# Kernel tuning notes

Hardware: AMD Instinct MI355X
Metric: run time of the kernel (lower is better)

## Reference

```python
"""Hybrid bidirectional encoder trunk with parallel head groups (Hymba-style).

Two request groups share the same parameter arrays:
  x_prompt (BATCH, SEQ, D_MODEL), p_prompt (DEPTH, BATCH, SEQ, PLE_DIM) -> y_prompt (BATCH, SEQ, D_MODEL)
  x_sample (DEC_BATCH, DEC_SEQ, D_MODEL), p_sample (DEPTH, DEC_BATCH, DEC_SEQ, PLE_DIM) -> y_sample (DEC_BATCH, DEC_SEQ, D_MODEL)
Each layer: RMSNorm -> one combined input projection whose columns are partitioned among three mixers
(windowed GQA with per-head sink and shared T5 relative bias; short gated convolution; bidirectional RG-LRU),
each branch multiplied by its own SiLU gate path, concatenated -> one output projection -> residual add;
then a sigmoid-gated per-layer input embedding is added to the residual. Final RMSNorm.
"""
import math
import jax, jax.numpy as jnp
from jax import lax
import numpy as np

D_MODEL = 2048
BATCH = 2
SEQ = 8192
DEPTH = 2
DEC_BATCH = 8
DEC_SEQ = 2048

N_HEADS = 8
N_KV_HEADS = 2
HEAD_DIM = 128
Q_GROUP = N_HEADS // N_KV_HEADS
ATTN_WIDTH = N_HEADS * HEAD_DIM
KV_WIDTH = N_KV_HEADS * HEAD_DIM
WINDOW = 128
BLOCK = 128
N_BUCKETS = 32
MAX_DISTANCE = 128
CONV_WIDTH = D_MODEL // 4
CONV_K = 3
LRU_WIDTH = D_MODEL // 4
LRU_HEADS = 4
LRU_BLOCK = LRU_WIDTH // LRU_HEADS
LRU_CONV_K = 4
LRU_C = 8.0
MIX_WIDTH = ATTN_WIDTH + CONV_WIDTH + LRU_WIDTH
IN_SPLITS = (ATTN_WIDTH, KV_WIDTH, KV_WIDTH, ATTN_WIDTH,
             CONV_WIDTH, CONV_WIDTH, CONV_WIDTH, CONV_WIDTH,
             LRU_WIDTH, LRU_WIDTH)
IN_WIDTH = sum(IN_SPLITS)
PLE_DIM = 256
NORM_EPS = 1e-6
NEG_INF = -1e30


def _rmsnorm(x, g):
    x32 = x.astype(jnp.float32)
    y = x32 * lax.rsqrt(jnp.mean(x32 * x32, axis=-1, keepdims=True) + NORM_EPS)
    return (y * g.astype(jnp.float32)).astype(x.dtype)


def _t5_bucket(rel):
    half = N_BUCKETS // 2
    max_exact = half // 2
    ret = jnp.where(rel > 0, half, 0).astype(jnp.int32)
    n = jnp.abs(rel)
    nf = jnp.maximum(n, 1).astype(jnp.float32)
    large = max_exact + (jnp.log(nf / max_exact) / math.log(MAX_DISTANCE / max_exact)
                         * (half - max_exact)).astype(jnp.int32)
    large = jnp.minimum(large, half - 1)
    return ret + jnp.where(n < max_exact, n, large)


def _depthwise_conv(x, w, pad):
    c = x.shape[-1]
    return lax.conv_general_dilated(
        x, w[:, None, :].astype(x.dtype), window_strides=(1,), padding=[pad],
        dimension_numbers=('NWC', 'WIO', 'NWC'), feature_group_count=c)


def _windowed_gqa(q, k, v, rel_table, sink):
    b, s = q.shape[0], q.shape[1]
    nb = s // BLOCK
    qb = q.reshape(b, nb, BLOCK, N_KV_HEADS, Q_GROUP, HEAD_DIM)

    def band(t):
        tp = jnp.pad(t, ((0, 0), (BLOCK, BLOCK), (0, 0)))
        tp = tp.reshape(b, nb + 2, BLOCK, N_KV_HEADS, HEAD_DIM)
        return jnp.concatenate([tp[:, :-2], tp[:, 1:-1], tp[:, 2:]], axis=2)

    kb, vb = band(k), band(v)
    scores = jnp.einsum('bnqkgd,bnckd->bnkgqc', qb, kb).astype(jnp.float32) * (HEAD_DIM ** -0.5)
    q_off = jnp.arange(BLOCK, dtype=jnp.int32)[:, None]
    c_off = jnp.arange(3 * BLOCK, dtype=jnp.int32)[None, :]
    rel = c_off - BLOCK - q_off
    bias = rel_table.astype(jnp.float32)[_t5_bucket(rel)]
    bias = jnp.transpose(bias, (2, 0, 1)).reshape(N_KV_HEADS, Q_GROUP, BLOCK, 3 * BLOCK)
    key_pos = jnp.arange(nb, dtype=jnp.int32)[:, None] * BLOCK - BLOCK + c_off
    valid = (jnp.abs(rel) <= WINDOW)[None] & ((key_pos >= 0) & (key_pos < s))[:, None, :]
    scores = jnp.where(valid[None, :, None, None], scores + bias, NEG_INF)
    sink32 = sink.astype(jnp.float32).reshape(N_KV_HEADS, Q_GROUP, 1, 1)
    m = jnp.maximum(jnp.max(scores, axis=-1, keepdims=True), sink32)
    e = jnp.exp(scores - m)
    den = jnp.sum(e, axis=-1, keepdims=True) + jnp.exp(sink32 - m)
    probs = (e / den).astype(v.dtype)
    out = jnp.einsum('bnkgqc,bnckd->bnqkgd', probs, vb)
    return out.reshape(b, s, ATTN_WIDTH)


def _lin_combine(left, right):
    a_l, b_l = left
    a_r, b_r = right
    return a_l * a_r, a_r * b_l + b_r


def _rglru_direction(x, conv_w, conv_b, w_a, b_a, w_i, b_i, lam, pad, reverse):
    b, s = x.shape[0], x.shape[1]
    xc = _depthwise_conv(x, conv_w, pad) + conv_b.astype(x.dtype)
    xh = xc.reshape(b, s, LRU_HEADS, LRU_BLOCK)
    r = jax.nn.sigmoid(jnp.einsum('bshi,hij->bshj', xh, w_a).reshape(b, s, LRU_WIDTH).astype(jnp.float32)
                       + b_a.astype(jnp.float32))
    i = jax.nn.sigmoid(jnp.einsum('bshi,hij->bshj', xh, w_i).reshape(b, s, LRU_WIDTH).astype(jnp.float32)
                       + b_i.astype(jnp.float32))
    log_a = -LRU_C * r * jax.nn.softplus(-lam.astype(jnp.float32))
    a = jnp.exp(log_a)
    u = jnp.sqrt(-jnp.expm1(2.0 * log_a)) * (i * xc.astype(jnp.float32))
    _, hs = lax.associative_scan(_lin_combine, (a, u), reverse=reverse, axis=1)
    return hs


def _layer(h, p, norm_g, w_in, w_out, rel_table, sink, conv_w, lru_conv_w, lru_conv_b,
           lru_w_a, lru_b_a, lru_w_i, lru_b_i, lru_L, ple_norm, ple_w_gate, ple_w_proj):
    u = _rmsnorm(h, norm_g)
    z = jnp.einsum('bsd,de->bse', u, w_in)
    idx = np.cumsum(IN_SPLITS)[:-1].tolist()
    q, k, v, g_attn, c_b, c_c, c_x, g_conv, x_lru, g_lru = jnp.split(z, idx, axis=-1)
    y_attn = _windowed_gqa(q, k, v, rel_table, sink) * jax.nn.silu(g_attn)
    y_conv = c_b * _depthwise_conv(c_c * c_x, conv_w, (1, 1)) * jax.nn.silu(g_conv)
    y_fwd = _rglru_direction(x_lru, lru_conv_w[0], lru_conv_b[0], lru_w_a[0], lru_b_a[0],
                             lru_w_i[0], lru_b_i[0], lru_L[0], (LRU_CONV_K - 1, 0), False)
    y_bwd = _rglru_direction(x_lru, lru_conv_w[1], lru_conv_b[1], lru_w_a[1], lru_b_a[1],
                             lru_w_i[1], lru_b_i[1], lru_L[1], (0, LRU_CONV_K - 1), True)
    y_lru = (y_fwd + y_bwd).astype(h.dtype) * jax.nn.silu(g_lru)
    mix = jnp.concatenate([y_attn, y_conv, y_lru], axis=-1)
    h = h + jnp.einsum('bse,ed->bsd', mix, w_out)
    gate = jax.nn.sigmoid(jnp.einsum('bsd,de->bse', _rmsnorm(h, ple_norm), ple_w_gate))
    return h + gate * jnp.einsum('bsp,pd->bsd', p, ple_w_proj)


def _trunk(x, p, norm_mix, w_in, w_out, rel_bias, attn_sink, conv_w, lru_conv_w, lru_conv_b,
           lru_w_a, lru_b_a, lru_w_i, lru_b_i, lru_L, ple_norm, ple_w_gate, ple_w_proj, final_norm):
    h = x
    for l in range(DEPTH):
        h = _layer(h, p[l], norm_mix[l], w_in[l], w_out[l], rel_bias, attn_sink[l], conv_w[l],
                   lru_conv_w[l], lru_conv_b[l], lru_w_a[l], lru_b_a[l], lru_w_i[l], lru_b_i[l],
                   lru_L[l], ple_norm[l], ple_w_gate[l], ple_w_proj[l])
    return _rmsnorm(h, final_norm)


def setup_inputs(seed: int = 0) -> dict:
    key = jax.random.key(seed)
    ks = jax.random.split(key, 24)
    f32 = jnp.float32

    def nrm(k, shape, scale):
        return scale * jax.random.normal(k, shape, f32)

    a0 = jax.random.uniform(ks[16], (DEPTH, 2, LRU_WIDTH), f32, 0.9, 0.999)
    s0 = a0 ** (1.0 / LRU_C)
    lru_L = jnp.log(s0) - jnp.log1p(-s0)
    return {
        'x_prompt': nrm(ks[0], (BATCH, SEQ, D_MODEL), 1.0),
        'x_sample': nrm(ks[1], (DEC_BATCH, DEC_SEQ, D_MODEL), 1.0),
        'p_prompt': nrm(ks[2], (DEPTH, BATCH, SEQ, PLE_DIM), 1.0),
        'p_sample': nrm(ks[3], (DEPTH, DEC_BATCH, DEC_SEQ, PLE_DIM), 1.0),
        'norm_mix': 1.0 + nrm(ks[4], (DEPTH, D_MODEL), 0.02),
        'w_in': nrm(ks[5], (DEPTH, D_MODEL, IN_WIDTH), D_MODEL ** -0.5),
        'w_out': nrm(ks[6], (DEPTH, MIX_WIDTH, D_MODEL), MIX_WIDTH ** -0.5),
        'rel_bias': nrm(ks[7], (N_BUCKETS, N_HEADS), 0.5),
        'attn_sink': nrm(ks[8], (DEPTH, N_HEADS), 0.5),
        'conv_w': nrm(ks[9], (DEPTH, CONV_K, CONV_WIDTH), CONV_K ** -0.5),
        'lru_conv_w': nrm(ks[10], (DEPTH, 2, LRU_CONV_K, LRU_WIDTH), LRU_CONV_K ** -0.5),
        'lru_conv_b': nrm(ks[11], (DEPTH, 2, LRU_WIDTH), 0.02),
        'lru_w_a': nrm(ks[12], (DEPTH, 2, LRU_HEADS, LRU_BLOCK, LRU_BLOCK), LRU_BLOCK ** -0.5),
        'lru_b_a': nrm(ks[13], (DEPTH, 2, LRU_WIDTH), 0.1),
        'lru_w_i': nrm(ks[14], (DEPTH, 2, LRU_HEADS, LRU_BLOCK, LRU_BLOCK), LRU_BLOCK ** -0.5),
        'lru_b_i': nrm(ks[15], (DEPTH, 2, LRU_WIDTH), 0.1),
        'lru_L': lru_L,
        'ple_norm': 1.0 + nrm(ks[17], (DEPTH, D_MODEL), 0.02),
        'ple_w_gate': nrm(ks[18], (DEPTH, D_MODEL, D_MODEL), D_MODEL ** -0.5),
        'ple_w_proj': nrm(ks[19], (DEPTH, PLE_DIM, D_MODEL), PLE_DIM ** -0.5),
        'final_norm': 1.0 + nrm(ks[20], (D_MODEL,), 0.02),
    }


def reference(x_prompt, x_sample, p_prompt, p_sample, norm_mix, w_in, w_out, rel_bias, attn_sink,
              conv_w, lru_conv_w, lru_conv_b, lru_w_a, lru_b_a, lru_w_i, lru_b_i, lru_L,
              ple_norm, ple_w_gate, ple_w_proj, final_norm):
    y_prompt = _trunk(x_prompt, p_prompt, norm_mix, w_in, w_out, rel_bias, attn_sink, conv_w,
                      lru_conv_w, lru_conv_b, lru_w_a, lru_b_a, lru_w_i, lru_b_i, lru_L,
                      ple_norm, ple_w_gate, ple_w_proj, final_norm)
    y_sample = _trunk(x_sample, p_sample, norm_mix, w_in, w_out, rel_bias, attn_sink, conv_w,
                      lru_conv_w, lru_conv_b, lru_w_a, lru_b_a, lru_w_i, lru_b_i, lru_L,
                      ple_norm, ple_w_gate, ple_w_proj, final_norm)
    return (y_prompt, y_sample)
```

## Files before the change

### kernel.hip

```cpp
#include <hip/hip_runtime.h>
#include <hip/hip_cooperative_groups.h>
#include <cstdio>
#include <cstdint>
namespace cg = cooperative_groups;
namespace pg8 {
#define PG8_LAS __attribute__((address_space(3)))
typedef unsigned short bf16_t;
typedef short bf16x8 __attribute__((ext_vector_type(8)));
typedef float f32x4 __attribute__((ext_vector_type(4)));
typedef unsigned u32x4 __attribute__((ext_vector_type(4)));
constexpr int BM = 256, BK = 64, HALF = 128, HTB = HALF * BK * 2  , STAGE_BYTES = 8 * HTB, NXCD = 8, WGM = 8;

__host__ __device__ __forceinline__ int lds_byte(int r, int c) { const int st = (r >> 4) * 2 + (c >> 5), rr = r & 15, cc = c & 31, ob = rr * 64 + cc * 2; return st * 1024 + (ob ^ (((ob >> 9) & 1) << 5)); }
__host__ __device__ __forceinline__ void stage_rc(int b, int& R, int& C) { const int st = b / 1024, sb = b % 1024, swz = sb ^ (((sb >> 9) & 1) << 5); R = (st >> 1) * 16 + swz / 64; C = (st & 1) * 32 + (swz % 64) / 2; }
__host__ __device__ __forceinline__ int perm32(int rho) { const int n = rho >> 4, i = rho & 15; return 8 * (i >> 2) + 4 * n + (i & 3); }

struct Unit { int pm, pn; };
struct Gemm { const bf16_t* A; const bf16_t* Bt; int M, N, K; };

struct StaticOrder {
    int nM, nN, nwg, G, c;
    __host__ __device__ void init(int M, int N, int G_, int c_) { nM = M / BM; nN = N / BM; nwg = nM * nN; G = G_; c = c_; }
    __host__ __device__ bool next(int i, Unit& u) const {
        const long L = (long)i * G + c; if (L >= nwg) return false;
// ... 171 lines not shown
            }
        }
        if constexpr (ALIGN_EPI) { if (wr == 0) PG8_BAR; }
        if constexpr (!Epi::AFTER_DRAIN) { E(acc, cur, wr, wc, fr, fq); S.done(cur); }
        if (!has_next) break;
#pragma unroll
        for (int a = 0; a < 2; ++a)
#pragma unroll
            for (int b = 0; b < 2; ++b)
#pragma unroll
                for (int m = 0; m < 4; ++m)
#pragma unroll
                    for (int n = 0; n < 2; ++n) acc[a][b][m][n] = (f32x4){0.f, 0.f, 0.f, 0.f};
        cur = nxt; cA = nA; cB = nB; ++ui;
        if constexpr (ALIGN_EPI) { if (wr == 1) PG8_BAR; }
    }
    PG8_WAIT_V(0);
    if constexpr (!ALIGN_EPI) { if (wr == 0) PG8_BAR; }
    PG8_BAR;
    if constexpr (Epi::AFTER_DRAIN) { E.fused(acc, cur, wr, wc, fr, fq, lds, wid, lane); S.done(cur); }
#undef PG8_SA
#undef PG8_SB
#undef PG8_STAGE
#undef PG8_LDA
#undef PG8_LDB
#undef PG8_MMA
#undef PG8_WAIT_V
#undef PG8_WAIT_L
#undef PG8_BAR
#undef PG8_SCHED
}
}
#define LAS __attribute__((address_space(3)))
typedef unsigned short bf16;
typedef unsigned v4u __attribute__((ext_vector_type(4)));
typedef unsigned v2u __attribute__((ext_vector_type(2)));
typedef float v2f __attribute__((ext_vector_type(2)));
typedef float f32x4 __attribute__((ext_vector_type(4)));
typedef float f32x16 __attribute__((ext_vector_type(16)));
typedef short bf16x8 __attribute__((ext_vector_type(8)));
typedef short s16x4 __attribute__((ext_vector_type(4)));
constexpr int MTOK = 32768, DMOD = 2048, NZ = 5632, PLE = 256, NCHUNK = MTOK / 128;
constexpr int ZQ = 0, ZK = 1024, ZV = 1280, ZGA = 1536, ZCB = 2560, ZCC = 3072, ZCX = 3584, ZGC = 4096, ZXL = 4608, ZGL = 5120;
constexpr float LOG2E = 1.4426950408889634f;
constexpr int NWAVES = 8, NTHR = 512;
constexpr int LDS_BYTES = 147456;
constexpr size_t MiB = 1u << 20;
constexpr size_t WS_SSQ = 0;
constexpr size_t WS_AGG = 1 * MiB;
constexpr size_t WS_WL = 3 * MiB;
constexpr size_t WS_WPROJ = 4 * MiB;
constexpr size_t WS_CTL = 6 * MiB, CTL_BYTES = 16384;
constexpr size_t WS_WIN = 8 * MiB;
constexpr size_t WS_WOUT = 52 * MiB;
constexpr size_t WS_WGATE = 68 * MiB;
constexpr size_t WS_PB = 84 * MiB;
constexpr size_t WS_HBA = 116 * MiB;
constexpr size_t WS_HBB = 244 * MiB;
constexpr size_t WS_MIX = 372 * MiB;
constexpr size_t WS_PP = 500 * MiB;
constexpr size_t WS_Z = 628 * MiB;
constexpr size_t WS_END = 980 * MiB;

struct Params {
    const float *x_prompt, *x_sample, *p_prompt, *p_sample, *norm_mix, *w_in, *w_out, *rel_bias, *attn_sink, *conv_w, *lru_conv_w, *lru_conv_b,
                *lru_w_a, *lru_b_a, *lru_w_i, *lru_b_i, *lru_L, *ple_norm, *ple_w_gate, *ple_w_proj, *final_norm;
    float* out; unsigned char* ws;
};

__device__ __forceinline__ unsigned f2bf(float f) { unsigned u = __builtin_bit_cast(unsigned, f); return (u + 0x7fffu + ((u >> 16) & 1u)) >> 16; }
__device__ __forceinline__ unsigned pk2(float lo, float hi) { unsigned r; asm("v_cvt_pk_bf16_f32 %0, %1, %2" : "=v"(r) : "v"(lo), "v"(hi)); return r; }
__device__ __forceinline__ float bflo(unsigned w) { return __builtin_bit_cast(float, w << 16); }
__device__ __forceinline__ float bfhi(unsigned w) { return __builtin_bit_cast(float, w & 0xffff0000u); }
__device__ __forceinline__ float bf1(bf16 v) { return __builtin_bit_cast(float, (unsigned)v << 16); }
__device__ __forceinline__ float sigm(float x) { return __builtin_amdgcn_rcpf(1.f + __expf(-x)); }
__device__ __forceinline__ float silu(float x) { return x * sigm(x); }
__device__ __forceinline__ float wave_sum(float v) {
#pragma unroll
    for (int o = 1; o < 64; o <<= 1) v += __shfl_xor(v, o);
    return v;
}
__device__ __forceinline__ void seq_of_chunk(int c, int& s0, int& ns) { if (c < 128) { s0 = c & ~63; ns = 64; } else { s0 = c & ~15; ns = 16; } }

__device__ __forceinline__ void transpose_item(const float* W, int K, int N, bf16* WT, const float* kscale, LAS float* scr, int item, int lane) {
    const int nblk = N / 32, kb = item / nblk, nb = item % nblk, k0 = 64 * kb, n0 = 32 * nb;
#pragma unroll 8
    for (int i = 0; i < 32; ++i) { const int kk = 2 * i + (lane >> 5); float v = W[(size_t)(k0 + kk) * N + n0 + (lane & 31)]; if (kscale) v *= kscale[k0 + kk]; scr[kk * 33 + (lane & 31)] = v; }
    asm volatile("s_waitcnt lgkmcnt(0)" ::: "memory");
    const int c = lane & 7;
#pragma unroll
    for (int j = 0; j < 4; ++j) { const int n = (lane >> 3) + 8 * j; const LAS float* s = scr + (8 * c) * 33 + n;
        v4u o; o.x = pk2(s[0 * 33], s[1 * 33]); o.y = pk2(s[2 * 33], s[3 * 33]); o.z = pk2(s[4 * 33], s[5 * 33]); o.w = pk2(s[6 * 33], s[7 * 33]);
        *(v4u*)(WT + (size_t)(n0 + n) * K + k0 + 8 * c) = o; }
    asm volatile("s_waitcnt lgkmcnt(0)" ::: "memory");
}

__device__ __forceinline__ void p0_prologue(const Params& P, LAS unsigned char* lds, int tid, int G) {
    asm volatile("" : "+v"(tid));
    const int lane = tid & 63, wave = tid >> 6;
    const int gw = blockIdx.x * NWAVES + wave, NGW = G * NWAVES;
    const long gt = (long)blockIdx.x * NTHR + tid, NGT = (long)G * NTHR;
    unsigned char* ws = P.ws;
    { float* ssq = (float*)(ws + WS_SSQ); for (long i = gt; i < 4L * MTOK; i += NGT) ssq[MTOK + i] = 0.f; }
    LAS float* scr = (LAS float*)(lds + wave * 16384);
    constexpr int I_IN = (DMOD / 64) * (NZ / 32), I_SQ = (DMOD / 64) * (DMOD / 32), I_PR = (PLE / 64) * (DMOD / 32), I_L1 = (128 / 64) * (128 / 32), I_L = 16 * I_L1;
    constexpr int I_LAYER = I_IN + 2 * I_SQ + I_PR + I_L;
    for (int it = gw; it < 2 * I_LAYER; it += NGW) {
        const int l = it / I_LAYER; int r = it % I_LAYER;
        if (r < I_IN) { transpose_item(P.w_in + (size_t)l * DMOD * NZ, DMOD, NZ, (bf16*)(ws + WS_WIN) + (size_t)l * NZ * DMOD, P.norm_mix + l * DMOD, scr, r, lane); continue; } r -= I_IN;
        if (r < I_SQ) { transpose_item(P.w_out + (size_t)l * DMOD * DMOD, DMOD, DMOD, (bf16*)(ws + WS_WOUT) + (size_t)l * DMOD * DMOD, nullptr, scr, r, lane); continue; } r -= I_SQ;
        if (r < I_SQ) { transpose_item(P.ple_w_gate + (size_t)l * DMOD * DMOD, DMOD, DMOD, (bf16*)(ws + WS_WGATE) + (size_t)l * DMOD * DMOD, P.ple_norm + l * DMOD, scr, r, lane); continue; } r -= I_SQ;
        if (r < I_PR) { transpose_item(P.ple_w_proj + (size_t)l * PLE * DMOD, PLE, DMOD, (bf16*)(ws + WS_WPROJ) + (size_t)l * DMOD * PLE, nullptr, scr, r, lane); continue; } r -= I_PR;
        { const int mat = r / I_L1, sub = r % I_L1;
          const int dir = mat >> 3, which = (mat >> 2) & 1, h = mat & 3;
          const float* src = (which ? P.lru_w_i : P.lru_w_a) + ((size_t)((l * 2 + dir) * 4 + h)) * 128 * 128;
          bf16* dst = (bf16*)(ws + WS_WL) + ((size_t)(((l * 2 + dir) * 2 + which) * 4 + h)) * 128 * 128;
          transpose_item(src, 128, 128, dst, nullptr, scr, sub, lane); }
    }
    { bf16* hbA = (bf16*)(ws + WS_HBA); float* ssq = (float*)(ws + WS_SSQ);
      for (int row = gw; row < MTOK; row += NGW) {
          const float* xr = (row < 16384 ? P.x_prompt + (size_t)row * DMOD : P.x_sample + (size_t)(row - 16384) * DMOD);
          float s = 0.f;
#pragma unroll
          for (int j = 0; j < 8; ++j) { const f32x4 v = *(const f32x4*)(xr + 4 * lane + 256 * j); s += v[0] * v[0] + v[1] * v[1] + v[2] * v[2] + v[3] * v[3];
              v2u o; o.x = pk2(v[0], v[1]); o.y = pk2(v[2], v[3]); *(v2u*)(hbA + (size_t)row * DMOD + 4 * lane + 256 * j) = o; }
          s = wave_sum(s); if (lane == 0) ssq[row] = s; } }
    { bf16* pb = (bf16*)(ws + WS_PB);
      for (long i = gt; i < 2L * MTOK * PLE / 4; i += NGT) { const long e = i * 4; const int l = (int)(e / ((long)MTOK * PLE)); const long r = e % ((long)MTOK * PLE);
          const float* src = (r < 16384L * PLE) ? P.p_prompt + (size_t)l * 16384 * PLE + r : P.p_sample + (size_t)l * 16384 * PLE + (r - 16384L * PLE);
          const f32x4 v = *(const f32x4*)src; v2u o; o.x = pk2(v[0], v[1]); o.y = pk2(v[2], v[3]); *(v2u*)(pb + e) = o; } }
}

__device__ __forceinline__ int t5_bucket(int rel) {
    const int n = rel < 0 ? -rel : rel;
    int b = n < 8 ? n : 8 + (n >= 12) + (n >= 16) + (n >= 23) + (n >= 32) + (n >= 46) + (n >= 64) + (n >= 91);
    return b + (rel > 0 ? 16 : 0);
}
constexpr int AT_KP = 272, AT_VP = 320, AT_KB = 64 * AT_KP, AT_VB = 64 * AT_VP, AT_V0 = 2 * AT_KB, AT_TAB = AT_V0 + 2 * AT_VB, AT_TW = 384;

__device__ __forceinline__ void attn_build_tab(LAS unsigned char* lds, const float* rel_bias, int tid) {
    asm volatile("" : "+v"(tid));
    LAS float* tab = (LAS float*)(lds + AT_TAB);
    for (int i = tid; i < 8 * AT_TW; i += NTHR) { const int hd = i / AT_TW, rel = i % AT_TW - 192;
        tab[i] = (rel >= -128 && rel <= 128) ? rel_bias[t5_bucket(rel) * 8 + hd] * LOG2E : -1.0e30f; }
}

__device__ __forceinline__ void attn_item(LAS unsigned char* lds, int item, const bf16* z, bf16* mix, const float* sink, int tid) {
    asm volatile("" : "+v"(tid));
    const int c = item >> 2, kvh = (item >> 1) & 1, qhalf = item & 1;
    int s0, ns; seq_of_chunk(c, s0, ns);
    const int w = tid >> 6, lane = tid & 63, ql = lane & 31, h = lane >> 5;
    const int head = kvh * 4 + (w >> 1);
    const int tb = c * 128, tq = tb + qhalf * 64 + (w & 1) * 32 + ql;
    const int seq_lo = s0 * 128, seq_hi = (s0 + ns) * 128, kwin0 = tb - 128 + qhalf * 64;
    int j_lo = 0, j_hi = 4;
    while (kwin0 + 64 * j_lo < seq_lo) ++j_lo;
    while (kwin0 + 64 * j_hi + 64 > seq_hi) --j_hi;
    bf16x8 qf[8];
    { const bf16* qp = z + (size_t)tq * NZ + ZQ + head * 128 + 8 * h;
#pragma unroll
      for (int ks = 0; ks < 8; ++ks) qf[ks] = *(const bf16x8*)(qp + 16 * ks); }
    float m = sink[head] * LOG2E, lsum = (h == 0) ? 1.f : 0.f;
    f32x16 O[4];
#pragma unroll
    for (int dt = 0; dt < 4; ++dt)
#pragma unroll
        for (int i = 0; i < 16; ++i) O[dt][i] = 0.f;
    const LAS float* tabh = (const LAS float*)(lds + AT_TAB) + head * AT_TW;
    const float c1 = 0.08838834764831845f * LOG2E;
    v4u stg[4];
    const int pkey = tid >> 4, pc = tid & 15;
    auto prefetch = [&](int j) {
        const bf16* base = z + (size_t)(kwin0 + 64 * j + pkey) * NZ + kvh * 128 + pc * 8;
        stg[0] = *(const v4u*)(base + ZK); stg[1] = *(const v4u*)(base + ZK + (size_t)32 * NZ);
        stg[2] = *(const v4u*)(base + ZV); stg[3] = *(const v4u*)(base + ZV + (size_t)32 * NZ);
    };
    prefetch(j_lo);
    const int g4 = lane >> 4, q4 = (lane & 15) >> 2, p4 = lane & 3;
    for (int j = j_lo; j <= j_hi; ++j) {
        LAS unsigned char* Kb = lds + (j & 1) * AT_KB; LAS unsigned char* Vb = lds + AT_V0 + (j & 1) * AT_VB;
        *(LAS v4u*)(Kb + pkey * AT_KP + pc * 16) = stg[0]; *(LAS v4u*)(Kb + (pkey + 32) * AT_KP + pc * 16) = stg[1];
        *(LAS v4u*)(Vb + pkey * AT_VP + pc * 16) = stg[2]; *(LAS v4u*)(Vb + (pkey + 32) * AT_VP + pc * 16) = stg[3];
        if (j < j_hi) prefetch(j + 1);
        __syncthreads();
        f32x16 s[2];
#pragma unroll
        for (int kt = 0; kt < 2; ++kt) {
#pragma unroll
            for (int i = 0; i < 16; ++i) s[kt][i] = 0.f;
#pragma unroll
            for (int ks = 0; ks < 8; ++ks) { const bf16x8 kf = *(const LAS bf16x8*)(Kb + (kt * 32 + ql) * AT_KP + (16 * ks + 8 * h) * 2);
                s[kt] = __builtin_amdgcn_mfma_f32_32x32x16_bf16(kf, qf[ks], s[kt], 0, 0, 0); }
        }
        float mx = -3.0e38f;
#pragma unroll
        for (int kt = 0; kt < 2; ++kt) { const LAS float* tp = tabh + ((kwin0 + 64 * j + 32 * kt + 4 * h) - tq + 192);
#pragma unroll
            for (int i = 0; i < 16; ++i) { const float t = s[kt][i] * c1 + tp[(i & 3) + 8 * (i >> 2)]; s[kt][i] = t; mx = fmaxf(mx, t); } }
        mx = fmaxf(mx, __shfl_xor(mx, 32));
        const float mn = fmaxf(m, mx), alpha = __builtin_amdgcn_exp2f(m - mn); m = mn;
        float ps = 0.f;
// ... 175 lines not shown
    __syncthreads();
}

#define XB_TMO      128
#define XB_XCNT(j)  (256  + 64 * (j))
#define XB_XSUB(j)  (1280 + 64 * (j))
#define XB_XGEN(j)  (2304 + 64 * (j))
#define XB_TOP      3328
#define XB_TOPGEN   3392
#define XCD_BAR_WORDS 3456
#define XB_SPIN_CAP (1u << 18)

__device__ __forceinline__ unsigned xb_ld(unsigned* p)              { return __hip_atomic_load(p, __ATOMIC_RELAXED, __HIP_MEMORY_SCOPE_AGENT); }
__device__ __forceinline__ unsigned xb_add(unsigned* p, unsigned v) { return __hip_atomic_fetch_add(p, v, __ATOMIC_RELAXED, __HIP_MEMORY_SCOPE_AGENT); }
__device__ __forceinline__ unsigned xb_xcc_id() { return (unsigned)__builtin_amdgcn_s_getreg((3 << 11) | 20) & 0xFu; }
#define XB_SPIN(cond, bar) do { unsigned _sp = 0; while (cond) { __builtin_amdgcn_s_sleep(1); \
    if ((++_sp & 255u) == 0u) { if (xb_ld(&(bar)[XB_TMO])) break; if (_sp > XB_SPIN_CAP) { atomicAdd(&(bar)[XB_TMO], 1u); break; } } } } while (0)

struct XcdBarrier {
    unsigned* bar; unsigned x;
    volatile LAS unsigned* st;
};

__device__ __forceinline__ XcdBarrier xcd_barrier_post(unsigned* bar, volatile LAS unsigned* st) {
    XcdBarrier b; b.bar = bar; b.x = xb_xcc_id(); b.st = st;
    if (threadIdx.x == 0) (void)xb_add(&bar[XB_XCNT(b.x)], 1u);
    return b;
}
__device__ __forceinline__ void xcd_barrier_complete(unsigned* bar, unsigned x, unsigned& nloc, unsigned& nx) {
    const unsigned G = gridDim.x * gridDim.y * gridDim.z;
    unsigned sum, cnt, mine, sp = 0u;
    for (;;) {
        sum = 0u; cnt = 0u; mine = 0u;
#pragma unroll
        for (unsigned j = 0; j < 16; ++j) { const unsigned c = xb_ld(&bar[XB_XCNT(j)]); sum += c; cnt += (c > 0u) ? 1u : 0u; mine = (j == x) ? c : mine; }
        if (sum == G) break;
        __builtin_amdgcn_s_sleep(1);
        if ((++sp & 255u) == 0u) { if (xb_ld(&bar[XB_TMO])) break; if (sp > XB_SPIN_CAP) { atomicAdd(&bar[XB_TMO], 1u); break; } }
    }
    nloc = mine > 0u ? mine : 1u; nx = cnt > 0u ? cnt : 1u;
}

__device__ __forceinline__ void xcd_barrier(const XcdBarrier& b) {
    asm volatile("s_waitcnt vmcnt(0)" ::: "memory");
    __syncthreads();
    if (threadIdx.x == 0) {
        unsigned* bar = b.bar;
        __builtin_amdgcn_s_waitcnt(0);
        unsigned nloc = b.st[0], nx = b.st[1];
        if (nloc == 0u) { xcd_barrier_complete(bar, b.x, nloc, nx); b.st[0] = nloc; b.st[1] = nx; }
        const unsigned old = xb_add(&bar[XB_XSUB(b.x)], 1u);
        const unsigned gen = old / nloc;
        if (old + 1u == (gen + 1u) * nloc) {
            __builtin_amdgcn_fence(__ATOMIC_RELEASE, "agent");
            asm volatile("s_waitcnt vmcnt(0)" ::: "memory");
            const unsigned og = xb_add(&bar[XB_TOP], 1u);
            const unsigned tg = og / nx;
            if (og + 1u == (tg + 1u) * nx) xb_add(&bar[XB_TOPGEN], 1u);
            else XB_SPIN(xb_ld(&bar[XB_TOPGEN]) == tg, bar);
            __builtin_amdgcn_fence(__ATOMIC_ACQUIRE, "agent");
            xb_add(&bar[XB_XGEN(b.x)], 1u);
            asm volatile("s_waitcnt vmcnt(0)" ::: "memory");
        } else {
            XB_SPIN(xb_ld(&bar[XB_XGEN(b.x)]) == gen, bar);
            __builtin_amdgcn_fence(__ATOMIC_ACQUIRE, "agent");
            asm volatile("s_waitcnt vmcnt(0)" ::: "memory");
        }
    }
    __syncthreads();
}

#ifndef PH_LO
#define PH_LO 0
#endif
__global__ void __launch_bounds__(NTHR, 2) fwd_megakernel(Params P) {
    extern __shared__ __attribute__((aligned(16))) unsigned char lds_raw[];
    LAS unsigned char* lds = (LAS unsigned char*)lds_raw;
    cg::grid_group grid = cg::this_grid();
    const int tid = threadIdx.x, G = gridDim.x;
    unsigned char* ws = P.ws;
    volatile LAS unsigned* MISC = (volatile LAS unsigned*)(lds + LDS_BYTES - 64);
    if (tid < 16) MISC[tid] = 0u;
    __syncthreads();
    XcdBarrier xbar = xcd_barrier_post((unsigned*)(ws + WS_CTL), MISC);
    float* ssq = (float*)(ws + WS_SSQ); float* agg = (float*)(ws + WS_AGG);
    bf16* hbA = (bf16*)(ws + WS_HBA); bf16* hbB = (bf16*)(ws + WS_HBB); bf16* mix = (bf16*)(ws + WS_MIX); bf16* pp = (bf16*)(ws + WS_PP); bf16* z = (bf16*)(ws + WS_Z);

#ifndef NO_P0
    p0_prologue(P, lds, tid, G);
#ifdef DUP_P0
    __syncthreads(); p0_prologue(P, lds, tid, G);
#endif
#endif
    if (P.ws == nullptr) grid.sync();
    xcd_barrier(xbar);
#ifdef DUP_SYNC
#pragma unroll 1
    for (int r = 0; r < 10; ++r) xcd_barrier(xbar);
#endif
#pragma unroll 1
    for (int l = 0; l < 2; ++l) {
        { pg8::Gemm g{hbA, (const bf16*)(ws + WS_WIN) + (size_t)l * NZ * DMOD, MTOK, NZ, DMOD}; pg8::StaticOrder S; S.init(MTOK, NZ, G, (int)blockIdx.x);
          pg8::EpiZ E{z, NZ, ssq + (size_t)(2 * l) * MTOK};
          pg8::gemm_phase<pg8::EpiZ, pg8::StaticOrder, true, true>(lds, g, S, E);
#ifdef DUP_A
          pg8::gemm_phase<pg8::EpiZ, pg8::StaticOrder, true, true>(lds, g, S, E);
#endif
 }
        { pg8::Gemm g{(const bf16*)(ws + WS_PB) + (size_t)l * MTOK * PLE, (const bf16*)(ws + WS_WPROJ) + (size_t)l * DMOD * PLE, MTOK, DMOD, PLE}; pg8::StaticOrder S; S.init(MTOK, DMOD, G, (int)blockIdx.x);
          pg8::EpiZ E{pp, DMOD, nullptr};
#ifndef NO_GP
          pg8::gemm_phase<pg8::EpiZ, pg8::StaticOrder, true, true>(lds, g, S, E);
#endif
 }
        xcd_barrier(xbar);
#ifdef DUP_MIX
        for (int rep = 0; rep < 2; ++rep) {
#endif
        LruLayer LP{P.lru_conv_w + (size_t)l * 2 * 4 * 512, P.lru_conv_b + l * 1024, P.lru_b_a + l * 1024, P.lru_b_i + l * 1024, P.lru_L + l * 1024, (const bf16*)(ws + WS_WL) + (size_t)l * 16 * 16384};
        bf16* LL = hbB; bf16* PFB = hbB + (size_t)MTOK * 512;
        for (int it = blockIdx.x; it < NCHUNK * 4; it += G) lru_heavy(lds, it, z, LP, agg, LL, PFB, tid);
#ifdef DUP_HEAVY
        for (int it = blockIdx.x; it < NCHUNK * 4; it += G) lru_heavy(lds, it, z, LP, agg, LL, PFB, tid);
#endif
        xcd_barrier(xbar);
        attn_build_tab(lds, P.rel_bias, tid);
        __syncthreads();
#ifndef NO_ATTN
        for (int it = blockIdx.x; it < NCHUNK * 4; it += G) attn_item(lds, it, z, mix, P.attn_sink + l * 8, tid);
#ifdef DUP_ATTN
        for (int it = blockIdx.x; it < NCHUNK * 4; it += G) attn_item(lds, it, z, mix, P.attn_sink + l * 8, tid);
#endif
#endif
        for (int it = blockIdx.x; it < NCHUNK; it += G) lru_light(lds, it, z, mix, agg, LL, PFB, tid);
#ifdef DUP_LIGHT
        for (int it = blockIdx.x; it < NCHUNK; it += G) lru_light(lds, it, z, mix, agg, LL, PFB, tid);
#endif
#ifndef NO_CONV
        conv_phase(z, mix, P.conv_w + (size_t)l * 3 * 512, G, tid);
#ifdef DUP_CONV
        conv_phase(z, mix, P.conv_w + (size_t)l * 3 * 512, G, tid);
#endif
#endif
        xcd_barrier(xbar);
#ifdef DUP_MIX
        }
#endif
        { pg8::Gemm g{mix, (const bf16*)(ws + WS_WOUT) + (size_t)l * DMOD * DMOD, MTOK, DMOD, DMOD}; pg8::StaticOrder S; S.init(MTOK, DMOD, G, (int)blockIdx.x);
          pg8::EpiRes E{hbA, hbB, ssq + (size_t)(2 * l + 1) * MTOK};
#ifndef NO_GC
          pg8::gemm_phase<pg8::EpiRes, pg8::StaticOrder, true, true>(lds, g, S, E);
#endif
 }
        xcd_barrier(xbar);
        { pg8::Gemm g{hbB, (const bf16*)(ws + WS_WGATE) + (size_t)l * DMOD * DMOD, MTOK, DMOD, DMOD}; pg8::StaticOrder S; S.init(MTOK, DMOD, G, (int)blockIdx.x);
          pg8::EpiGate E{ssq + (size_t)(2 * l + 1) * MTOK, hbB, pp, hbA, ssq + (size_t)(2 * l + 2) * MTOK};
#ifndef NO_GD
          pg8::gemm_phase<pg8::EpiGate, pg8::StaticOrder, true, true>(lds, g, S, E);
#endif
 }
        xcd_barrier(xbar);
    }
    { const int lane = tid & 63, gw = blockIdx.x * NWAVES + (tid >> 6), NGW = G * NWAVES; const float* sf = ssq + (size_t)4 * MTOK;
      for (int row = gw; row < MTOK; row += NGW) { const float rs = rsqrtf(sf[row] * (1.f / DMOD) + 1e-6f); float* orow = P.out + (size_t)row * DMOD; const bf16* hrow = hbA + (size_t)row * DMOD;
#pragma unroll
          for (int j = 0; j < 4; ++j) { const int cidx = 8 * lane + 512 * j; const v4u hv = *(const v4u*)(hrow + cidx); const f32x4 g0 = *(const f32x4*)(P.final_norm + cidx), g1 = *(const f32x4*)(P.final_norm + cidx + 4);
              f32x4 v0, v1; v0[0] = bflo(hv.x) * rs * g0[0]; v0[1] = bfhi(hv.x) * rs * g0[1]; v0[2] = bflo(hv.y) * rs * g0[2]; v0[3] = bfhi(hv.y) * rs * g0[3];
              v1[0] = bflo(hv.z) * rs * g1[0]; v1[1] = bfhi(hv.z) * rs * g1[1]; v1[2] = bflo(hv.w) * rs * g1[2]; v1[3] = bfhi(hv.w) * rs * g1[3];
              *(f32x4*)(orow + cidx) = v0; *(f32x4*)(orow + cidx + 4) = v1; } } }
}

extern "C" void kernel_launch(void* const* d_in, const int* in_sizes, int n_in, void* d_out, int out_size, void* d_ws, size_t ws_size, hipStream_t stream) {
    static int grid_blocks = 0;
    if (!grid_blocks) {
        if (n_in != 21 || ws_size < WS_END) { fprintf(stderr, "kernel_launch: unexpected n_in %d / ws_size %zu\n", n_in, ws_size); grid_blocks = -1; return; }
        int dev = 0, cus = 0, per_cu = 0;
        (void)hipGetDevice(&dev);
        (void)hipDeviceGetAttribute(&cus, hipDeviceAttributeMultiprocessorCount, dev);
        (void)hipFuncSetAttribute((const void*)fwd_megakernel, hipFuncAttributeMaxDynamicSharedMemorySize, LDS_BYTES);
        (void)hipOccupancyMaxActiveBlocksPerMultiprocessor(&per_cu, (const void*)fwd_megakernel, NTHR, LDS_BYTES);
        if (per_cu < 1) { fprintf(stderr, "kernel_launch: occupancy query says %d blocks/CU\n", per_cu); per_cu = 1; }
        grid_blocks = cus;
    }
    if (grid_blocks < 0) return;
    (void)hipMemsetAsync((unsigned char*)d_ws + WS_CTL, 0, CTL_BYTES, stream);
    Params p{};
    const float** pf = (const float**)&p;
    for (int i = 0; i < 21; ++i) pf[i] = (const float*)d_in[i];
    p.out = (float*)d_out; p.ws = (unsigned char*)d_ws;
    void* args[] = {&p};
    hipError_t e = hipLaunchCooperativeKernel((void*)fwd_megakernel, dim3(grid_blocks), dim3(NTHR), args, LDS_BYTES, stream);
    if (e != hipSuccess) fprintf(stderr, "cooperative launch failed: %s (grid %d)\n", hipGetErrorString(e), grid_blocks);
}
```

Measured before the change: 3.527 ms.

## Pipeline weight transposes with wider tiles, rebuild barrier state, remap attention items per XCD

The weight-transpose prologue now handles 64x64 tiles with vectorized f32x4 loads and software-pipelines them, loading the next tile while the current one is stored through LDS. The aim is to hide global-load latency in the one-time weight conversion. Barrier state is no longer kept in a long-lived struct; it is rebuilt at each barrier from scalar values, which should reduce register pressure. When the grid has 256 blocks, attention items are assigned so that each block handles four consecutive items, placing them for XCD locality. The trade-off is extra register use for double-buffered tiles, and the attention change only applies to a hardcoded grid size.

```diff
diff --git a/kernel.hip b/kernel.hip
--- a/kernel.hip
+++ b/kernel.hip
@@ -277,17 +277,38 @@
 }
 __device__ __forceinline__ void seq_of_chunk(int c, int& s0, int& ns) { if (c < 128) { s0 = c & ~63; ns = 64; } else { s0 = c & ~15; ns = 16; } }
 
-__device__ __forceinline__ void transpose_item(const float* W, int K, int N, bf16* WT, const float* kscale, LAS float* scr, int item, int lane) {
-    const int nblk = N / 32, kb = item / nblk, nb = item % nblk, k0 = 64 * kb, n0 = 32 * nb;
-#pragma unroll 8
-    for (int i = 0; i < 32; ++i) { const int kk = 2 * i + (lane >> 5); float v = W[(size_t)(k0 + kk) * N + n0 + (lane & 31)]; if (kscale) v *= kscale[k0 + kk]; scr[kk * 33 + (lane & 31)] = v; }
+struct TrDesc { const float* W; bf16* WT; const float* ks; int K, N, k0, n0; };
+__device__ __forceinline__ void tr_load(const TrDesc& d, int lane, f32x4 (&v)[16]) {
+    const float* p = d.W + (size_t)(d.k0 + (lane >> 4)) * d.N + d.n0 + 4 * (lane & 15);
+#pragma unroll
+    for (int i = 0; i < 16; ++i) v[i] = *(const f32x4*)(p + (size_t)(4 * i) * d.N);
+}
+__device__ __forceinline__ void tr_store(const TrDesc& d, int lane, const f32x4 (&v)[16], LAS float* scr) {
+#pragma unroll
+    for (int i = 0; i < 16; ++i) { const int kk = 4 * i + (lane >> 4); const float sc = d.ks ? d.ks[d.k0 + kk] : 1.f; LAS float* q = scr + kk * 65 + 4 * (lane & 15);
+        q[0] = v[i][0] * sc; q[1] = v[i][1] * sc; q[2] = v[i][2] * sc; q[3] = v[i][3] * sc; }
     asm volatile("s_waitcnt lgkmcnt(0)" ::: "memory");
     const int c = lane & 7;
 #pragma unroll
-    for (int j = 0; j < 4; ++j) { const int n = (lane >> 3) + 8 * j; const LAS float* s = scr + (8 * c) * 33 + n;
-        v4u o; o.x = pk2(s[0 * 33], s[1 * 33]); o.y = pk2(s[2 * 33], s[3 * 33]); o.z = pk2(s[4 * 33], s[5 * 33]); o.w = pk2(s[6 * 33], s[7 * 33]);
-        *(v4u*)(WT + (size_t)(n0 + n) * K + k0 + 8 * c) = o; }
+    for (int j = 0; j < 8; ++j) { const int n = (lane >> 3) + 8 * j; const LAS float* s = scr + (8 * c) * 65 + n;
+        v4u o; o.x = pk2(s[0 * 65], s[1 * 65]); o.y = pk2(s[2 * 65], s[3 * 65]); o.z = pk2(s[4 * 65], s[5 * 65]); o.w = pk2(s[6 * 65], s[7 * 65]);
+        *(v4u*)(d.WT + (size_t)(d.n0 + n) * d.K + d.k0 + 8 * c) = o; }
     asm volatile("s_waitcnt lgkmcnt(0)" ::: "memory");
+}
+constexpr int TI_IN = (DMOD / 64) * (NZ / 64), TI_SQ = (DMOD / 64) * (DMOD / 64), TI_PR = (PLE / 64) * (DMOD / 64), TI_L1 = 4, TI_L = 16 * TI_L1;
+constexpr int TI_LAYER = TI_IN + 2 * TI_SQ + TI_PR + TI_L;
+__device__ __forceinline__ TrDesc tr_decode(const Params& P, int it) {
+    unsigned char* ws = P.ws; TrDesc d; const int l = it / TI_LAYER; int r = it % TI_LAYER;
+    if (r < TI_IN) { d.W = P.w_in + (size_t)l * DMOD * NZ; d.K = DMOD; d.N = NZ; d.WT = (bf16*)(ws + WS_WIN) + (size_t)l * NZ * DMOD; d.ks = P.norm_mix + l * DMOD; }
+    else if ((r -= TI_IN) < TI_SQ) { d.W = P.w_out + (size_t)l * DMOD * DMOD; d.K = DMOD; d.N = DMOD; d.WT = (bf16*)(ws + WS_WOUT) + (size_t)l * DMOD * DMOD; d.ks = nullptr; }
+    else if ((r -= TI_SQ) < TI_SQ) { d.W = P.ple_w_gate + (size_t)l * DMOD * DMOD; d.K = DMOD; d.N = DMOD; d.WT = (bf16*)(ws + WS_WGATE) + (size_t)l * DMOD * DMOD; d.ks = P.ple_norm + l * DMOD; }
+    else if ((r -= TI_SQ) < TI_PR) { d.W = P.ple_w_proj + (size_t)l * PLE * DMOD; d.K = PLE; d.N = DMOD; d.WT = (bf16*)(ws + WS_WPROJ) + (size_t)l * DMOD * PLE; d.ks = nullptr; }
+    else { r -= TI_PR; const int mat = r / TI_L1; r = r % TI_L1;
+        const int dir = mat >> 3, which = (mat >> 2) & 1, h = mat & 3;
+        d.W = (which ? P.lru_w_i : P.lru_w_a) + ((size_t)((l * 2 + dir) * 4 + h)) * 128 * 128; d.K = 128; d.N = 128;
+        d.WT = (bf16*)(ws + WS_WL) + ((size_t)(((l * 2 + dir) * 2 + which) * 4 + h)) * 128 * 128; d.ks = nullptr; }
+    const int nblk = d.N / 64; d.k0 = 64 * (r / nblk); d.n0 = 64 * (r % nblk);
+    return d;
 }
 
 __device__ __forceinline__ void p0_prologue(const Params& P, LAS unsigned char* lds, int tid, int G) {
@@ -297,21 +318,17 @@
     const long gt = (long)blockIdx.x * NTHR + tid, NGT = (long)G * NTHR;
     unsigned char* ws = P.ws;
     { float* ssq = (float*)(ws + WS_SSQ); for (long i = gt; i < 4L * MTOK; i += NGT) ssq[MTOK + i] = 0.f; }
-    LAS float* scr = (LAS float*)(lds + wave * 16384);
-    constexpr int I_IN = (DMOD / 64) * (NZ / 32), I_SQ = (DMOD / 64) * (DMOD / 32), I_PR = (PLE / 64) * (DMOD / 32), I_L1 = (128 / 64) * (128 / 32), I_L = 16 * I_L1;
-    constexpr int I_LAYER = I_IN + 2 * I_SQ + I_PR + I_L;
-    for (int it = gw; it < 2 * I_LAYER; it += NGW) {
-        const int l = it / I_LAYER; int r = it % I_LAYER;
-        if (r < I_IN) { transpose_item(P.w_in + (size_t)l * DMOD * NZ, DMOD, NZ, (bf16*)(ws + WS_WIN) + (size_t)l * NZ * DMOD, P.norm_mix + l * DMOD, scr, r, lane); continue; } r -= I_IN;
-        if (r < I_SQ) { transpose_item(P.w_out + (size_t)l * DMOD * DMOD, DMOD, DMOD, (bf16*)(ws + WS_WOUT) + (size_t)l * DMOD * DMOD, nullptr, scr, r, lane); continue; } r -= I_SQ;
-        if (r < I_SQ) { transpose_item(P.ple_w_gate + (size_t)l * DMOD * DMOD, DMOD, DMOD, (bf16*)(ws + WS_WGATE) + (size_t)l * DMOD * DMOD, P.ple_norm + l * DMOD, scr, r, lane); continue; } r -= I_SQ;
-        if (r < I_PR) { transpose_item(P.ple_w_proj + (size_t)l * PLE * DMOD, PLE, DMOD, (bf16*)(ws + WS_WPROJ) + (size_t)l * DMOD * PLE, nullptr, scr, r, lane); continue; } r -= I_PR;
-        { const int mat = r / I_L1, sub = r % I_L1;
-          const int dir = mat >> 3, which = (mat >> 2) & 1, h = mat & 3;
-          const float* src = (which ? P.lru_w_i : P.lru_w_a) + ((size_t)((l * 2 + dir) * 4 + h)) * 128 * 128;
-          bf16* dst = (bf16*)(ws + WS_WL) + ((size_t)(((l * 2 + dir) * 2 + which) * 4 + h)) * 128 * 128;
-          transpose_item(src, 128, 128, dst, nullptr, scr, sub, lane); }
-    }
+    { LAS float* scr = (LAS float*)(lds + wave * 16640);
+      int it = gw; TrDesc d; f32x4 va[16];
+      if (it < 2 * TI_LAYER) { d = tr_decode(P, it); tr_load(d, lane, va); }
+      while (it < 2 * TI_LAYER) {
+          const int nx = it + NGW; TrDesc dn = d; f32x4 vb[16];
+          if (nx < 2 * TI_LAYER) { dn = tr_decode(P, nx); tr_load(dn, lane, vb); }
+          tr_store(d, lane, va, scr);
+          it = nx; d = dn;
+#pragma unroll
+          for (int i = 0; i < 16; ++i) va[i] = vb[i];
+      } }
     { bf16* hbA = (bf16*)(ws + WS_HBA); float* ssq = (float*)(ws + WS_SSQ);
       for (int row = gw; row < MTOK; row += NGW) {
           const float* xr = (row < 16384 ? P.x_prompt + (size_t)row * DMOD : P.x_sample + (size_t)(row - 16384) * DMOD);
@@ -653,7 +670,9 @@
     volatile LAS unsigned* MISC = (volatile LAS unsigned*)(lds + LDS_BYTES - 64);
     if (tid < 16) MISC[tid] = 0u;
     __syncthreads();
-    XcdBarrier xbar = xcd_barrier_post((unsigned*)(ws + WS_CTL), MISC);
+    (void)xcd_barrier_post((unsigned*)(ws + WS_CTL), MISC);
+#define GRID_BAR() do { unsigned char* w_ = P.ws; asm volatile("" : "+s"(w_)); XcdBarrier b_; b_.bar = (unsigned*)(w_ + WS_CTL); b_.x = xb_xcc_id(); \
+        b_.st = (volatile LAS unsigned*)(lds + LDS_BYTES - 64); xcd_barrier(b_); } while (0)
     float* ssq = (float*)(ws + WS_SSQ); float* agg = (float*)(ws + WS_AGG);
     bf16* hbA = (bf16*)(ws + WS_HBA); bf16* hbB = (bf16*)(ws + WS_HBB); bf16* mix = (bf16*)(ws + WS_MIX); bf16* pp = (bf16*)(ws + WS_PP); bf16* z = (bf16*)(ws + WS_Z);
 
@@ -664,10 +683,10 @@
 #endif
 #endif
     if (P.ws == nullptr) grid.sync();
-    xcd_barrier(xbar);
+    GRID_BAR();
 #ifdef DUP_SYNC
 #pragma unroll 1
-    for (int r = 0; r < 10; ++r) xcd_barrier(xbar);
+    for (int r = 0; r < 10; ++r) GRID_BAR();
 #endif
 #pragma unroll 1
     for (int l = 0; l < 2; ++l) {
@@ -684,7 +703,7 @@
           pg8::gemm_phase<pg8::EpiZ, pg8::StaticOrder, true, true>(lds, g, S, E);
 #endif
  }
-        xcd_barrier(xbar);
+        GRID_BAR();
 #ifdef DUP_MIX
         for (int rep = 0; rep < 2; ++rep) {
 #endif
@@ -694,10 +713,15 @@
 #ifdef DUP_HEAVY
         for (int it = blockIdx.x; it < NCHUNK * 4; it += G) lru_heavy(lds, it, z, LP, agg, LL, PFB, tid);
 #endif
-        xcd_barrier(xbar);
+        GRID_BAR();
         attn_build_tab(lds, P.rel_bias, tid);
         __syncthreads();
 #ifndef NO_ATTN
+        if (G == 256) {
+            const int xc = (blockIdx.x & 7) * 32 + (blockIdx.x >> 3);
+#pragma unroll 1
+            for (int r = 0; r < 4; ++r) attn_item(lds, xc * 4 + r, z, mix, P.attn_sink + l * 8, tid);
+        } else
         for (int it = blockIdx.x; it < NCHUNK * 4; it += G) attn_item(lds, it, z, mix, P.attn_sink + l * 8, tid);
 #ifdef DUP_ATTN
         for (int it = blockIdx.x; it < NCHUNK * 4; it += G) attn_item(lds, it, z, mix, P.attn_sink + l * 8, tid);
@@ -713,7 +737,7 @@
         conv_phase(z, mix, P.conv_w + (size_t)l * 3 * 512, G, tid);
 #endif
 #endif
-        xcd_barrier(xbar);
+        GRID_BAR();
 #ifdef DUP_MIX
         }
 #endif
@@ -723,14 +747,14 @@
           pg8::gemm_phase<pg8::EpiRes, pg8::StaticOrder, true, true>(lds, g, S, E);
 #endif
  }
-        xcd_barrier(xbar);
+        GRID_BAR();
         { pg8::Gemm g{hbB, (const bf16*)(ws + WS_WGATE) + (size_t)l * DMOD * DMOD, MTOK, DMOD, DMOD}; pg8::StaticOrder S; S.init(MTOK, DMOD, G, (int)blockIdx.x);
           pg8::EpiGate E{ssq + (size_t)(2 * l + 1) * MTOK, hbB, pp, hbA, ssq + (size_t)(2 * l + 2) * MTOK};
 #ifndef NO_GD
           pg8::gemm_phase<pg8::EpiGate, pg8::StaticOrder, true, true>(lds, g, S, E);
 #endif
  }
-        xcd_barrier(xbar);
+        GRID_BAR();
     }
     { const int lane = tid & 63, gw = blockIdx.x * NWAVES + (tid >> 6), NGW = G * NWAVES; const float* sf = ssq + (size_t)4 * MTOK;
       for (int row = gw; row < MTOK; row += NGW) { const float rs = rsqrtf(sf[row] * (1.f / DMOD) + 1e-6f); float* orow = P.out + (size_t)row * DMOD; const bf16* hrow = hbA + (size_t)row * DMOD;
```

After: 3.421 ms. 1.03x faster.
